# Kernel tuning notes

Hardware: AMD Instinct MI355X
Metric: run time of the kernel (lower is better)

Reference implementation:

```python
"""One inference step of a hybrid decoder layer stack (Hymba-style parallel head groups).

Each layer: RMSNorm -> single combined input projection whose columns are partitioned
between two parallel head groups reading the same normalised input:
  A) Griffin RG-LRU recurrent group (12 heads x 128): gelu gate branch * RG-LRU(conv4(x_a))
  B) short gated convolution group (8 channel groups x 128): B * conv3(C * v)
Each group output gets a per-head RMSNorm; the outputs are concatenated and sent through
ONE output projection, added to the residual. Then RMSNorm -> gated MLP whose gate branch
passes a causal depthwise width-3 convolution before GeLU (ConvFFN), residual add.
A final RMSNorm closes the trunk. 16 learned meta tokens are prepended to prompt sequences.

Inputs:
  x_prompt        (BATCH, SEQ, D_MODEL)
  x_sample        (DEC_BATCH, DEC_SEQ, D_MODEL)
  state_lru_h     (DEPTH, DEC_BATCH, D_A)              RG-LRU hidden state
  state_lru_conv  (DEPTH, DEC_BATCH, CONV_A-1, D_A)    last 3 pre-conv rows of RG-LRU branch
  state_sconv     (DEPTH, DEC_BATCH, CONV_B-1, D_B)    last 2 rows of C*v (short-conv input)
  state_ffn_conv  (DEPTH, DEC_BATCH, CONV_F-1, D_FF)   last 2 up-projected gate rows of ConvFFN
  meta_tokens     (N_META, D_MODEL)
  per-layer weights stacked on a leading DEPTH axis, g_final (D_MODEL,)

Output tuple:
  y_prompt            (BATCH, SEQ, D_MODEL)
  y_sample            (DEC_BATCH, DEC_SEQ, D_MODEL)
  new_p_lru_h         (DEPTH, BATCH, D_A)
  new_p_lru_conv      (DEPTH, BATCH, CONV_A-1, D_A)
  new_p_sconv         (DEPTH, BATCH, CONV_B-1, D_B)
  new_p_ffn_conv      (DEPTH, BATCH, CONV_F-1, D_FF)
  new_s_lru_h         (DEPTH, DEC_BATCH, D_A)
  new_s_lru_conv      (DEPTH, DEC_BATCH, CONV_A-1, D_A)
  new_s_sconv         (DEPTH, DEC_BATCH, CONV_B-1, D_B)
  new_s_ffn_conv      (DEPTH, DEC_BATCH, CONV_F-1, D_FF)
"""
import jax, jax.numpy as jnp
from jax import lax

D_MODEL = 2048
BATCH = 4
SEQ = 2048
DEPTH = 1
DEC_BATCH = 128
DEC_SEQ = 8

N_META = 16
D_A = 1536
LRU_BLOCK = 128
N_LRU_BLOCKS = D_A // LRU_BLOCK
CONV_A = 4
LRU_C = 8.0
D_B = 1024
N_SC_GROUPS = 8
CONV_B = 3
D_MIX = D_A + D_B
D_IN = 2 * D_A + 3 * D_B
D_FF = 3 * D_MODEL
CONV_F = 3
EPS = 1e-6


def rmsnorm(x, g):
    xf = x.astype(jnp.float32)
    ms = jnp.mean(xf * xf, axis=-1, keepdims=True)
    return (xf * lax.rsqrt(ms + EPS) * g.astype(jnp.float32)).astype(x.dtype)


def group_rmsnorm(y, g, n_groups):
    shp = y.shape
    yf = y.astype(jnp.float32).reshape(shp[:-1] + (n_groups, shp[-1] // n_groups))
    ms = jnp.mean(yf * yf, axis=-1, keepdims=True)
    yn = (yf * lax.rsqrt(ms + EPS)).reshape(shp)
    return (yn * g.astype(jnp.float32)).astype(y.dtype)


def causal_dwconv(x, buf, w):
    width = w.shape[0]
    t_len = x.shape[1]
    xp = jnp.concatenate([buf.astype(x.dtype), x], axis=1)
    w = w.astype(x.dtype)
    y = xp[:, 0:t_len] * w[0]
    for k in range(1, width):
        y = y + xp[:, k:k + t_len] * w[k]
    return y, xp[:, t_len:]


def rg_lru(x, h0, w_gate_a, b_gate_a, w_gate_x, b_gate_x, lam):
    bsz, t_len, _ = x.shape
    xf = x.astype(jnp.float32)
    xb = xf.reshape(bsz, t_len, N_LRU_BLOCKS, LRU_BLOCK)
    r = jax.nn.sigmoid(jnp.einsum("btnk,nkj->btnj", xb, w_gate_a.astype(jnp.float32)).reshape(bsz, t_len, D_A)
                       + b_gate_a.astype(jnp.float32))
    i = jax.nn.sigmoid(jnp.einsum("btnk,nkj->btnj", xb, w_gate_x.astype(jnp.float32)).reshape(bsz, t_len, D_A)
                       + b_gate_x.astype(jnp.float32))
    log_a = -LRU_C * r * jax.nn.softplus(-lam.astype(jnp.float32))
    a = jnp.exp(log_a)
    u = jnp.sqrt(-jnp.expm1(2.0 * log_a)) * (i * xf)

    def step(h, au):
        a_t, u_t = au
        h = a_t * h + u_t
        return h, h

    h_last, hs = lax.scan(step, h0.astype(jnp.float32),
                          (jnp.swapaxes(a, 0, 1), jnp.swapaxes(u, 0, 1)))
    return jnp.swapaxes(hs, 0, 1), h_last


def hybrid_layer(x, st_h, st_rconv, st_sconv, st_fconv,
                 g_mix, w_in, conv_a_w, conv_a_b, w_gate_a, b_gate_a, w_gate_x, b_gate_x,
                 lru_lambda, conv_b_w, g_out_a, g_out_b, w_o, g_ffn, w_up, conv_f_w,
                 conv_f_b, w_down):
    xn = rmsnorm(x, g_mix)
    z = jnp.einsum("btd,de->bte", xn, w_in)
    xa, ga, gb, gc, vb = jnp.split(z, [D_A, 2 * D_A, 2 * D_A + D_B, 2 * D_A + 2 * D_B], axis=-1)
    xa_c, new_rconv = causal_dwconv(xa, st_rconv, conv_a_w)
    xa_c = xa_c + conv_a_b
    hs, new_h = rg_lru(xa_c, st_h, w_gate_a, b_gate_a, w_gate_x, b_gate_x, lru_lambda)
    y_a = jax.nn.gelu(ga) * hs.astype(x.dtype)
    u = gc * vb
    uc, new_sconv = causal_dwconv(u, st_sconv, conv_b_w)
    y_b = gb * uc
    y_mix = jnp.concatenate([group_rmsnorm(y_a, g_out_a, N_LRU_BLOCKS),
                             group_rmsnorm(y_b, g_out_b, N_SC_GROUPS)], axis=-1)
    x = x + jnp.einsum("bte,ed->btd", y_mix, w_o)
    xn2 = rmsnorm(x, g_ffn)
    up = jnp.einsum("btd,df->btf", xn2, w_up)
    gate, val = jnp.split(up, [D_FF], axis=-1)
    gate_c, new_fconv = causal_dwconv(gate, st_fconv, conv_f_w)
    hid = jax.nn.gelu(gate_c + conv_f_b) * val
    x = x + jnp.einsum("btf,fd->btd", hid, w_down)
    return x, new_h, new_rconv, new_sconv, new_fconv


def setup_inputs(seed: int = 0) -> dict:
    key = jax.random.key(seed)
    ks = jax.random.split(key, 32)
    f32 = jnp.float32
    L = DEPTH

    def nrm(k, shape, scale):
        return jax.random.normal(k, shape, f32) * scale

    a0 = jax.random.uniform(ks[15], (L, D_A), f32, 0.9, 0.999)
    return {
        "x_prompt": nrm(ks[0], (BATCH, SEQ, D_MODEL), 1.0),
        "x_sample": nrm(ks[1], (DEC_BATCH, DEC_SEQ, D_MODEL), 1.0),
        "state_lru_h": nrm(ks[2], (L, DEC_BATCH, D_A), 0.5),
        "state_lru_conv": nrm(ks[3], (L, DEC_BATCH, CONV_A - 1, D_A), 1.0),
        "state_sconv": nrm(ks[4], (L, DEC_BATCH, CONV_B - 1, D_B), 1.0),
        "state_ffn_conv": nrm(ks[5], (L, DEC_BATCH, CONV_F - 1, D_FF), 1.0),
        "meta_tokens": nrm(ks[6], (N_META, D_MODEL), 1.0),
        "g_mix": 1.0 + nrm(ks[7], (L, D_MODEL), 0.02),
        "w_in": nrm(ks[8], (L, D_MODEL, D_IN), D_MODEL ** -0.5),
        "conv_a_w": nrm(ks[9], (L, CONV_A, D_A), CONV_A ** -0.5),
        "conv_a_b": nrm(ks[10], (L, D_A), 0.02),
        "w_gate_a": nrm(ks[11], (L, N_LRU_BLOCKS, LRU_BLOCK, LRU_BLOCK), LRU_BLOCK ** -0.5),
        "b_gate_a": nrm(ks[12], (L, D_A), 0.02),
        "w_gate_x": nrm(ks[13], (L, N_LRU_BLOCKS, LRU_BLOCK, LRU_BLOCK), LRU_BLOCK ** -0.5),
        "b_gate_x": nrm(ks[14], (L, D_A), 0.02),
        "lru_lambda": jnp.log(a0) - jnp.log1p(-a0),
        "conv_b_w": nrm(ks[16], (L, CONV_B, D_B), CONV_B ** -0.5),
        "g_out_a": 1.0 + nrm(ks[17], (L, D_A), 0.02),
        "g_out_b": 1.0 + nrm(ks[18], (L, D_B), 0.02),
        "w_o": nrm(ks[19], (L, D_MIX, D_MODEL), D_MIX ** -0.5),
        "g_ffn": 1.0 + nrm(ks[20], (L, D_MODEL), 0.02),
        "w_up": nrm(ks[21], (L, D_MODEL, 2 * D_FF), D_MODEL ** -0.5),
        "conv_f_w": nrm(ks[22], (L, CONV_F, D_FF), CONV_F ** -0.5),
        "conv_f_b": nrm(ks[23], (L, D_FF), 0.02),
        "w_down": nrm(ks[24], (L, D_FF, D_MODEL), D_FF ** -0.5),
        "g_final": 1.0 + nrm(ks[25], (D_MODEL,), 0.02),
    }


def reference(x_prompt, x_sample, state_lru_h, state_lru_conv, state_sconv, state_ffn_conv,
              meta_tokens, g_mix, w_in, conv_a_w, conv_a_b, w_gate_a, b_gate_a, w_gate_x,
              b_gate_x, lru_lambda, conv_b_w, g_out_a, g_out_b, w_o, g_ffn, w_up, conv_f_w,
              conv_f_b, w_down, g_final):
    dt = x_prompt.dtype
    meta = jnp.broadcast_to(meta_tokens.astype(dt)[None], (BATCH, N_META, D_MODEL))
    xp = jnp.concatenate([meta, x_prompt], axis=1)
    xs = x_sample
    zero_h = jnp.zeros((BATCH, D_A), jnp.float32)
    zero_rconv = jnp.zeros((BATCH, CONV_A - 1, D_A), dt)
    zero_sconv = jnp.zeros((BATCH, CONV_B - 1, D_B), dt)
    zero_fconv = jnp.zeros((BATCH, CONV_F - 1, D_FF), dt)

    p_h, p_rc, p_sc, p_fc = [], [], [], []
    s_h, s_rc, s_sc, s_fc = [], [], [], []
    for l in range(DEPTH):
        lw = (g_mix[l], w_in[l], conv_a_w[l], conv_a_b[l], w_gate_a[l], b_gate_a[l],
              w_gate_x[l], b_gate_x[l], lru_lambda[l], conv_b_w[l], g_out_a[l], g_out_b[l],
              w_o[l], g_ffn[l], w_up[l], conv_f_w[l], conv_f_b[l], w_down[l])
        xp, h1, rc1, sc1, fc1 = hybrid_layer(xp, zero_h, zero_rconv, zero_sconv, zero_fconv, *lw)
        xs, h2, rc2, sc2, fc2 = hybrid_layer(xs, state_lru_h[l], state_lru_conv[l],
                                             state_sconv[l], state_ffn_conv[l], *lw)
        p_h.append(h1); p_rc.append(rc1); p_sc.append(sc1); p_fc.append(fc1)
        s_h.append(h2); s_rc.append(rc2); s_sc.append(sc2); s_fc.append(fc2)

    y_prompt = rmsnorm(xp, g_final)[:, N_META:]
    y_sample = rmsnorm(xs, g_final)
    return (y_prompt, y_sample,
            jnp.stack(p_h), jnp.stack(p_rc), jnp.stack(p_sc), jnp.stack(p_fc),
            jnp.stack(s_h), jnp.stack(s_rc), jnp.stack(s_sc), jnp.stack(s_fc))
```

## Files before the change

### kernel.hip

```cpp
#include <hip/hip_runtime.h>
#include <cstdio>

#ifndef REP_MASK
#define REP_MASK 0x00
#endif
#ifndef MK_N_LAUNCHES
#define MK_N_LAUNCHES 1
#endif

#define LAS __attribute__((address_space(3)))
#define CAS __attribute__((address_space(4)))
typedef unsigned short bf16_t;
typedef short bf16x8 __attribute__((ext_vector_type(8)));
typedef float f32x4 __attribute__((ext_vector_type(4)));
typedef unsigned u32x4 __attribute__((ext_vector_type(4)));
typedef unsigned u32x2 __attribute__((ext_vector_type(2)));

constexpr int D = 2048, NMETA = 16, SEQ = 2048, TP = SEQ + NMETA, NB = 4, MPR = NB * TP;
constexpr int NS = 128, TS = 8, MSR = NS * TS, M = MPR + MSR;
constexpr int MP = 9472;
constexpr int DA = 1536, DB = 1024, DIN = 6144, DMIX = 2560, DFF = 6144, NH = 12;
constexpr float EPS = 1e-6f;
constexpr int NCH = 33;
constexpr size_t O_YP = 0, O_YS = O_YP + (size_t)NB * SEQ * D, O_PH = O_YS + (size_t)MSR * D, O_PRC = O_PH + NB * DA,
                 O_PSC = O_PRC + NB * 3 * DA, O_PFC = O_PSC + NB * 2 * DB, O_SH = O_PFC + NB * 2 * DFF, O_SRC = O_SH + NS * DA,
                 O_SSC = O_SRC + (size_t)NS * 3 * DA, O_SFC = O_SSC + (size_t)NS * 2 * DB, O_END = O_SFC + (size_t)NS * 2 * DFF;
constexpr size_t MiB = 1u << 20;
constexpr int CW_TK6 = 4096, CTL_WORDS = 4096 + 256 * 64;
constexpr int P6_SPLIT = 4, P4_SPLIT = 4, CW_TK4 = CW_TK6 + 64 * 64;
constexpr int GRID = 256;
constexpr size_t WS_WIN = 1 * MiB;
constexpr size_t WS_WO = WS_WIN + (size_t)DIN * D * 2;
constexpr size_t WS_WUP = WS_WO + (size_t)D * DMIX * 2;
constexpr size_t WS_WDN = WS_WUP + (size_t)2 * DFF * D * 2;
constexpr size_t WS_WG = WS_WDN + (size_t)D * DFF * 2;
constexpr size_t WS_XB = WS_WG + (size_t)2 * NH * 128 * 128 * 2;
constexpr size_t XB_ROWS = 9600;
constexpr size_t WS_Z = WS_XB + XB_ROWS * D * 2;
constexpr size_t WS_YM = WS_Z + (size_t)MP * DIN * 2;
constexpr size_t WS_RS1 = WS_YM + (size_t)MP * DMIX * 2;
constexpr size_t WS_SSQ = WS_RS1 + (size_t)MP * 4;
constexpr size_t WS_TOT = WS_SSQ + (size_t)MP * 32 * 4;
constexpr size_t WS_END = WS_TOT + (size_t)NB * NCH * DA * 2 * 4;

struct Params;
typedef const CAS Params& PRef;
struct Params {
    const float *x_prompt, *x_sample, *st_h, *st_rc, *st_sc, *st_fc, *meta, *g_mix, *w_in, *conv_a_w, *conv_a_b, *w_gate_a, *b_gate_a,
        *w_gate_x, *b_gate_x, *lam, *conv_b_w, *g_out_a, *g_out_b, *w_o, *g_ffn, *w_up, *conv_f_w, *conv_f_b, *w_down, *g_final;
    float* out; unsigned char* ws; int ph_lo, ph_hi;
};

__device__ __forceinline__ unsigned cvt_pk_bf16(float lo, float hi) { unsigned r; asm volatile("v_cvt_pk_bf16_f32 %0, %1, %2" : "=v"(r) : "v"(lo), "v"(hi)); return r; }
__device__ __forceinline__ float bf_lo(unsigned w) { return __builtin_bit_cast(float, w << 16); }
__device__ __forceinline__ float bf_hi(unsigned w) { return __builtin_bit_cast(float, w & 0xffff0000u); }
__device__ __forceinline__ void unpack8(const u32x4 w, float (&f)[8]) { f[0] = bf_lo(w.x); f[1] = bf_hi(w.x); f[2] = bf_lo(w.y); f[3] = bf_hi(w.y); f[4] = bf_lo(w.z); f[5] = bf_hi(w.z); f[6] = bf_lo(w.w); f[7] = bf_hi(w.w); }
__device__ __forceinline__ u32x4 pack8(const float (&f)[8]) { u32x4 w; w.x = cvt_pk_bf16(f[0], f[1]); w.y = cvt_pk_bf16(f[2], f[3]); w.z = cvt_pk_bf16(f[4], f[5]); w.w = cvt_pk_bf16(f[6], f[7]); return w; }
__device__ __forceinline__ float wave_sum(float v) {
#pragma unroll
    for (int o = 1; o < 64; o <<= 1) v += __shfl_xor(v, o);
    return v;
}
__device__ __forceinline__ float sum16(float v) {
    v += __shfl_xor(v, 1); v += __shfl_xor(v, 2); v += __shfl_xor(v, 4); v += __shfl_xor(v, 8); return v;
}
__device__ __forceinline__ float sigmoidf_(float x) { return __builtin_amdgcn_rcpf(1.0f + __expf(-x)); }
__device__ __forceinline__ float gelu_tanh(float x) {
    constexpr float K1 = -2.0f * 0.7978845608028654f * 1.4426950408889634f, K2 = K1 * 0.044715f;
    const float t = x * __builtin_fmaf(x * x, K2, K1);
    return x * __builtin_amdgcn_rcpf(1.0f + __builtin_amdgcn_exp2f(t));
}
__device__ __forceinline__ int opaque_tid() { int t = threadIdx.x; asm volatile("" : "+v"(t)); return t; }
typedef float f32x2 __attribute__((ext_vector_type(2)));
__device__ __forceinline__ f32x2 gelu_mul2(f32x2 g, f32x2 v) {
    constexpr float K1 = -2.0f * 0.7978845608028654f * 1.4426950408889634f, K2 = K1 * 0.044715f;
    const f32x2 t = g * ((g * g) * K2 + K1);
// ... 420 lines not shown
#pragma unroll
    for (int i = 0; i < 32; ++i) v[i] = src[(size_t)(2 * i) * N];
#pragma unroll
    for (int i = 0; i < 32; ++i) scr[(2 * i + (lane >> 5)) * 33 + (lane & 31)] = v[i];
    asm volatile("s_waitcnt lgkmcnt(0)" ::: "memory");
    int rbase = n0;
    if (mode == 1) { const int bj = n0 >= DFF ? 1 : 0, f = n0 - bj * DFF; rbase = 256 * (f >> 7) + 128 * bj + (f & 96); }
    const int c = lane & 7;
    f32x4 ks0 = (f32x4){1.f, 1.f, 1.f, 1.f}, ks1 = ks0;
    if (kscale) { ks0 = *(const f32x4*)(kscale + k0 + 8 * c); ks1 = *(const f32x4*)(kscale + k0 + 8 * c + 4); }
#pragma unroll
    for (int j = 0; j < 4; ++j) { const int n = (lane >> 3) + 8 * j; const LAS float* sp = scr + (8 * c) * 33 + n;
        u32x4 o; o.x = cvt_pk_bf16(sp[0 * 33] * ks0[0], sp[1 * 33] * ks0[1]); o.y = cvt_pk_bf16(sp[2 * 33] * ks0[2], sp[3 * 33] * ks0[3]);
        o.z = cvt_pk_bf16(sp[4 * 33] * ks1[0], sp[5 * 33] * ks1[1]); o.w = cvt_pk_bf16(sp[6 * 33] * ks1[2], sp[7 * 33] * ks1[3]);
        *(u32x4*)(WT + (size_t)(rbase + (mode == 2 ? n : invperm32(n))) * K + k0 + 8 * c) = o; }
    asm volatile("s_waitcnt lgkmcnt(0)" ::: "memory");
}
constexpr int I_IN = (D / 64) * (DIN / 32), I_O = (DMIX / 64) * (D / 32), I_UP = (D / 64) * (2 * DFF / 32), I_DN = (DFF / 64) * (D / 32), I_G = 2 * NH * 8;
constexpr int IT_O = I_IN, IT_UP = IT_O + I_O, IT_DN = IT_UP + I_UP, IT_G = IT_DN + I_DN, IT_END = IT_G + I_G;
__device__ __forceinline__ void convert_items(PRef p, LAS unsigned char* lds, int rank, int nwaves, int lo, int hi) {
    const int tid_ = opaque_tid(), lane = tid_ & 63, wave = tid_ >> 6;
    unsigned char* ws = p.ws;
    LAS float* scr = (LAS float*)(lds + wave * 16384);
    for (int it = lo + rank; it < hi; it += nwaves) {
        int r = it;
        if (r < I_IN) { p0_transpose_item(p.w_in, D, DIN, p.g_mix, (bf16_t*)(ws + WS_WIN), 0, scr, r, lane); continue; } r -= I_IN;
        if (r < I_O) { p0_transpose_item(p.w_o, DMIX, D, nullptr, (bf16_t*)(ws + WS_WO), 0, scr, r, lane); continue; } r -= I_O;
        if (r < I_UP) { p0_transpose_item(p.w_up, D, 2 * DFF, p.g_ffn, (bf16_t*)(ws + WS_WUP), 1, scr, r, lane); continue; } r -= I_UP;
        if (r < I_DN) { p0_transpose_item(p.w_down, DFF, D, nullptr, (bf16_t*)(ws + WS_WDN), 0, scr, r, lane); continue; } r -= I_DN;
        { const int mat = r >> 3, sub = r & 7, gsel = mat / NH, n = mat % NH;
          p0_transpose_item((gsel ? p.w_gate_x : p.w_gate_a) + (size_t)n * 128 * 128, 128, 128, nullptr, (bf16_t*)(ws + WS_WG) + (size_t)mat * 128 * 128, 0, scr, sub, lane); }
    }
}
constexpr int P1_TAIL_WG0 = (888 % 256), P4_TAIL_WG0 = (296 % 256) * P4_SPLIT, MIX_IDLE_WG0 = 228, IT_S1 = IT_O + 10600, IT_S2 = IT_S1 + 1600, IT_S3 = IT_S2 + 1600;
__device__ __forceinline__ void phase0(PRef p, LAS unsigned char* lds, int G) {
    const int tid = opaque_tid(), lane = tid & 63, wave = tid >> 6;
    unsigned char* ws = p.ws;
    const int gw = blockIdx.x * 8 + wave, NGW = G * 8;
    convert_items(p, lds, gw, NGW, 0, IT_O);
    convert_items(p, lds, gw, NGW, IT_G, IT_END);
    { bf16_t* xb = (bf16_t*)(ws + WS_XB) + (size_t)16 * D; float* rstd1 = (float*)(ws + WS_RS1);
      for (int m = gw; m < M; m += NGW) {
          const f32x4* xr = (const f32x4*)x_row_ptr(p.x_prompt, p.x_sample, p.meta, m) + lane;
          f32x4 v[8]; float s = 0.f;
#pragma unroll
          for (int j = 0; j < 8; ++j) { v[j] = xr[64 * j]; s += (v[j][0] * v[j][0] + v[j][1] * v[j][1]) + (v[j][2] * v[j][2] + v[j][3] * v[j][3]); }
          s = wave_sum(s);
          if (lane == 0) rstd1[m] = __builtin_amdgcn_rsqf(s * (1.0f / D) + EPS);
          u32x2* o = (u32x2*)(xb + (size_t)m * D) + lane;
#pragma unroll
          for (int j = 0; j < 8; ++j) { u32x2 w; w.x = cvt_pk_bf16(v[j][0], v[j][1]); w.y = cvt_pk_bf16(v[j][2], v[j][3]); o[64 * j] = w; }
      } }
}

__device__ __forceinline__ void branch_b(PRef p, int G) {
    const bf16_t* z = (const bf16_t*)(p.ws + WS_Z); bf16_t* ym = (bf16_t*)(p.ws + WS_YM);
    const int total = (M / 4) * 128;
    for (int idx = blockIdx.x * 512 + opaque_tid(); idx < total; idx += G * 512) {
        const int m0 = (idx >> 7) * 4, g = idx & 127, ch = 8 * g;
        int is_s, seq, t0; row_decode(m0, is_s, seq, t0);
        u32x4 rc[6], rv[6], rg[4];
#pragma unroll
        for (int k = 0; k < 6; ++k) {
            const int mm = (t0 - 2 + k >= 0) ? m0 - 2 + k : m0;
            rc[k] = *(const u32x4*)(z + (size_t)mm * DIN + 4096 + ch); rv[k] = *(const u32x4*)(z + (size_t)mm * DIN + 5120 + ch);
        }
#pragma unroll
// ... 10 lines not shown
        if (t0 == 0) {
#pragma unroll
            for (int k = 0; k < 2; ++k) {
                f32x4 a = (f32x4){0.f, 0.f, 0.f, 0.f}, b = a;
                if (is_s) { const float* sp = p.st_sc + ((size_t)seq * 2 + k) * DB + ch; a = *(const f32x4*)sp; b = *(const f32x4*)(sp + 4); }
#pragma unroll
                for (int e = 0; e < 4; ++e) { u[k][e] = a[e]; u[k][4 + e] = b[e]; }
            }
        }
        const int T = is_s ? TS : TP;
#pragma unroll
        for (int k = 0; k < 4; ++k) {
            float gb[8]; unpack8(rg[k], gb);
            float y[8]; float ss = 0.f;
#pragma unroll
            for (int e = 0; e < 8; ++e) {
                const float uc = (e < 4 ? w0a[e & 3] : w0b[e & 3]) * u[k][e] + (e < 4 ? w1a[e & 3] : w1b[e & 3]) * u[k + 1][e] + (e < 4 ? w2a[e & 3] : w2b[e & 3]) * u[k + 2][e];
                y[e] = gb[e] * uc; ss += y[e] * y[e];
            }
            ss = sum16(ss);
            const float rn = __builtin_amdgcn_rsqf(ss * (1.0f / 128.0f) + EPS);
#pragma unroll
            for (int e = 0; e < 8; ++e) y[e] = y[e] * rn * (e < 4 ? goa[e & 3] : gob[e & 3]);
            *(u32x4*)(ym + (size_t)(m0 + k) * DMIX + DA + ch) = pack8(y);
            const int t = t0 + k;
            if (t >= T - 2) { float* so = p.out + (is_s ? O_SSC : O_PSC) + ((size_t)seq * 2 + (t - (T - 2))) * DB + ch;
                *(f32x4*)so = (f32x4){u[k + 2][0], u[k + 2][1], u[k + 2][2], u[k + 2][3]}; *(f32x4*)(so + 4) = (f32x4){u[k + 2][4], u[k + 2][5], u[k + 2][6], u[k + 2][7]}; }
        }
    }
}

constexpr int LW_STRIDE = 272, L_WA = 0, L_WX = 128 * LW_STRIDE, L_CT = 2 * 128 * LW_STRIDE, L_LRU_END = L_CT + 9 * 128 * 4;
static_assert(L_LRU_END <= 131072, "mixer LDS");
constexpr int LRU_WG_PER_HEAD = 19, LRU_NSEG = 33, LRU_PITEMS = NB * LRU_NSEG, LRU_SITEMS = MSR / 64;
static_assert(LRU_WG_PER_HEAD * 8 >= LRU_PITEMS + LRU_SITEMS, "waves per head");

template <int CTRL, int BANK> __device__ __forceinline__ float dppfb(float old, float src) {
    return __builtin_bit_cast(float, __builtin_amdgcn_update_dpp(__builtin_bit_cast(int, old), __builtin_bit_cast(int, src), CTRL, 0xF, BANK, false));
}
__device__ __forceinline__ float bcast15(float x, int lane) {
    return __builtin_bit_cast(float, __builtin_amdgcn_ds_bpermute(((lane & 48) | 15) << 2, __builtin_bit_cast(int, x)));
}
__device__ __forceinline__ void scan16(float& P, float& S) {
    float Sd, Pd;
    Sd = dppf<0x111>(0.f, S); Pd = dppf<0x111>(1.f, P); S = __builtin_fmaf(P, Sd, S); P *= Pd;
    Sd = dppf<0x112>(0.f, S); Pd = dppf<0x112>(1.f, P); S = __builtin_fmaf(P, Sd, S); P *= Pd;
    Sd = dppf<0x114>(0.f, S); Pd = dppf<0x114>(1.f, P); S = __builtin_fmaf(P, Sd, S); P *= Pd;
    Sd = dppf<0x118>(0.f, S); Pd = dppf<0x118>(1.f, P); S = __builtin_fmaf(P, Sd, S); P *= Pd;
}
__device__ __forceinline__ void scan16x2(float& P1, float& S1, float& P2, float& S2) {
    asm volatile(
        "s_nop 1\n\t"
        "v_fmac_f32_dpp %1, %1, %0 row_shr:1 row_mask:0xf bank_mask:0xf bound_ctrl:1\n\t"
        "v_fmac_f32_dpp %3, %3, %2 row_shr:1 row_mask:0xf bank_mask:0xf bound_ctrl:1\n\t"
        "v_mul_f32_dpp %0, %0, %0 row_shr:1 row_mask:0xf bank_mask:0xf\n\t"
        "v_mul_f32_dpp %2, %2, %2 row_shr:1 row_mask:0xf bank_mask:0xf\n\t"
        "v_fmac_f32_dpp %1, %1, %0 row_shr:2 row_mask:0xf bank_mask:0xf bound_ctrl:1\n\t"
        "v_fmac_f32_dpp %3, %3, %2 row_shr:2 row_mask:0xf bank_mask:0xf bound_ctrl:1\n\t"
        "v_mul_f32_dpp %0, %0, %0 row_shr:2 row_mask:0xf bank_mask:0xf\n\t"
        "v_mul_f32_dpp %2, %2, %2 row_shr:2 row_mask:0xf bank_mask:0xf\n\t"
        "v_fmac_f32_dpp %1, %1, %0 row_shr:4 row_mask:0xf bank_mask:0xf bound_ctrl:1\n\t"
        "v_fmac_f32_dpp %3, %3, %2 row_shr:4 row_mask:0xf bank_mask:0xf bound_ctrl:1\n\t"
        "v_mul_f32_dpp %0, %0, %0 row_shr:4 row_mask:0xf bank_mask:0xf\n\t"
        "v_mul_f32_dpp %2, %2, %2 row_shr:4 row_mask:0xf bank_mask:0xf\n\t"
        "v_fmac_f32_dpp %1, %1, %0 row_shr:8 row_mask:0xf bank_mask:0xf bound_ctrl:1\n\t"
        "v_fmac_f32_dpp %3, %3, %2 row_shr:8 row_mask:0xf bank_mask:0xf bound_ctrl:1\n\t"
        "v_mul_f32_dpp %0, %0, %0 row_shr:8 row_mask:0xf bank_mask:0xf\n\t"
        "v_mul_f32_dpp %2, %2, %2 row_shr:8 row_mask:0xf bank_mask:0xf\n\t"
        "s_nop 0"
        : "+v"(P1), "+v"(S1), "+v"(P2), "+v"(S2));
}
__device__ __forceinline__ void scan8(float& P, float& S, int t) {
    float Sd, Pd;
    Sd = dppf<0x111>(0.f, S); Pd = dppf<0x111>(1.f, P); if (t < 1) { Sd = 0.f; Pd = 1.f; } S = __builtin_fmaf(P, Sd, S); P *= Pd;
    Sd = dppf<0x112>(0.f, S); Pd = dppf<0x112>(1.f, P); if (t < 2) { Sd = 0.f; Pd = 1.f; } S = __builtin_fmaf(P, Sd, S); P *= Pd;
    Sd = dppfb<0x114, 0xA>(0.f, S); Pd = dppfb<0x114, 0xA>(1.f, P); S = __builtin_fmaf(P, Sd, S); P *= Pd;
}

template <int PASS, bool IS_S>
__device__ __forceinline__ void lru_wave_item(PRef p, LAS unsigned char* lds, int n, int b, int seg) {
    const int lane = opaque_tid() & 63, fr = lane & 15, fq = lane >> 4;
    const bf16_t* z = (const bf16_t*)(p.ws + WS_Z);
    bf16_t* ym = (bf16_t*)(p.ws + WS_YM);
    float* tot = (float*)(p.ws + WS_TOT);
    const LAS float* CT = (const LAS float*)(lds + L_CT) + 8 * fq;
    const int gch = n * 128 + 8 * fq;
    const int r0 = IS_S ? MPR + b * 64 : b * TP + seg * 64;
    const int nblk = IS_S ? 4 : (seg == LRU_NSEG - 1 ? 1 : 4);
    float hin[4][8], Pt[4][8];
    u32x4 prevx[4];
#pragma unroll
    for (int ks = 0; ks < 4; ++ks) {
#pragma unroll
        for (int e = 0; e < 8; ++e) { hin[ks][e] = 0.f; Pt[ks][e] = 1.f; }
        prevx[ks] = (u32x4){0u, 0u, 0u, 0u};
    }
    if constexpr (!IS_S) {
        if (seg > 0) {
#pragma unroll
            for (int ks = 0; ks < 4; ++ks) prevx[ks] = *(const u32x4*)(z + (size_t)(r0 - 16 + fr) * DIN + gch + 32 * ks);
            if constexpr (PASS == 2) {
#pragma unroll 1
                for (int round = 0; round < 2; ++round) {
                    const int s = 16 * round + fr;
                    if (16 * round >= seg) break;
                    const bool have = s < seg;
                    const float* tp = tot + ((size_t)(b * LRU_NSEG + (have ? s : 0)) * 2) * DA + gch;
#pragma unroll
                    for (int ks = 0; ks < 4; ++ks) {
                        const f32x4 P0 = *(const f32x4*)(tp + 32 * ks), P1 = *(const f32x4*)(tp + 32 * ks + 4), S0 = *(const f32x4*)(tp + DA + 32 * ks), S1 = *(const f32x4*)(tp + DA + 32 * ks + 4);
#pragma unroll
                        for (int e = 0; e < 8; e += 2) {
                            float Pa = have ? (e < 4 ? P0[e & 3] : P1[e & 3]) : 1.f, Sa = have ? (e < 4 ? S0[e & 3] : S1[e & 3]) : 0.f;
                            float Pb = have ? (e < 4 ? P0[(e + 1) & 3] : P1[(e + 1) & 3]) : 1.f, Sb = have ? (e < 4 ? S0[(e + 1) & 3] : S1[(e + 1) & 3]) : 0.f;
                            scan16x2(Pa, Sa, Pb, Sb);
                            hin[ks][e] = __builtin_fmaf(bcast15(Pa, lane), hin[ks][e], bcast15(Sa, lane));
                            hin[ks][e + 1] = __builtin_fmaf(bcast15(Pb, lane), hin[ks][e + 1], bcast15(Sb, lane));
                        }
                    }
                }
            }
        }
    }
    u32x4 xnext[4];
#pragma unroll
    for (int ks = 0; ks < 4; ++ks) xnext[ks] = *(const u32x4*)(z + (size_t)(r0 + fr) * DIN + gch + 32 * ks);
#pragma unroll 1
    for (int blk = 0; blk < nblk; ++blk) {
        const int r = r0 + 16 * blk + fr;
        const int t8 = fr & 7, sq = (r - MPR) >> 3;
        u32x4 x4[4], g4[4];
#pragma unroll
        for (int ks = 0; ks < 4; ++ks) { x4[ks] = xnext[ks]; if constexpr (PASS == 2) g4[ks] = *(const u32x4*)(z + (size_t)r * DIN + DA + gch + 32 * ks); }
        { const int rn_ = (blk + 1 < nblk) ? r + 16 : r;
#pragma unroll
          for (int ks = 0; ks < 4; ++ks) xnext[ks] = *(const u32x4*)(z + (size_t)rn_ * DIN + gch + 32 * ks); }
        float xc[4][8];
        bf16x8 bfrag[4];
#pragma unroll
        for (int ks = 0; ks < 4; ++ks) {
            float xf[8]; unpack8(x4[ks], xf);
            const f32x4 w0a = *(const LAS f32x4*)(CT + 0 * 128 + 32 * ks), w0b = *(const LAS f32x4*)(CT + 0 * 128 + 32 * ks + 4);
            const f32x4 w1a = *(const LAS f32x4*)(CT + 1 * 128 + 32 * ks), w1b = *(const LAS f32x4*)(CT + 1 * 128 + 32 * ks + 4);
            const f32x4 w2a = *(const LAS f32x4*)(CT + 2 * 128 + 32 * ks), w2b = *(const LAS f32x4*)(CT + 2 * 128 + 32 * ks + 4);
            const f32x4 w3a = *(const LAS f32x4*)(CT + 3 * 128 + 32 * ks), w3b = *(const LAS f32x4*)(CT + 3 * 128 + 32 * ks + 4);
            const f32x4 cba = *(const LAS f32x4*)(CT + 4 * 128 + 32 * ks), cbb = *(const LAS f32x4*)(CT + 4 * 128 + 32 * ks + 4);
            if constexpr (IS_S) {
                const float* sp = p.st_rc + (size_t)sq * 3 * DA + gch + 32 * ks;
                const f32x4 b0a = *(const f32x4*)sp, b0b = *(const f32x4*)(sp + 4), b1a = *(const f32x4*)(sp + DA), b1b = *(const f32x4*)(sp + DA + 4), b2a = *(const f32x4*)(sp + 2 * DA), b2b = *(const f32x4*)(sp + 2 * DA + 4);
#pragma unroll
                for (int e = 0; e < 8; ++e) {
                    const float bb0 = e < 4 ? b0a[e & 3] : b0b[e & 3], bb1 = e < 4 ? b1a[e & 3] : b1b[e & 3], bb2 = e < 4 ? b2a[e & 3] : b2b[e & 3];
                    const float s1 = dppf<0x111>(0.f, xf[e]), s2 = dppf<0x112>(0.f, xf[e]), s3 = dppf<0x113>(0.f, xf[e]);
                    const float x1 = t8 >= 1 ? s1 : bb2;
                    const float x2 = t8 >= 2 ? s2 : (t8 == 1 ? bb2 : bb1);
                    const float x3 = t8 >= 3 ? s3 : (t8 == 2 ? bb2 : (t8 == 1 ? bb1 : bb0));
                    const float w0 = e < 4 ? w0a[e & 3] : w0b[e & 3], w1 = e < 4 ? w1a[e & 3] : w1b[e & 3], w2 = e < 4 ? w2a[e & 3] : w2b[e & 3], w3 = e < 4 ? w3a[e & 3] : w3b[e & 3];
                    xc[ks][e] = (e < 4 ? cba[e & 3] : cbb[e & 3]) + w3 * xf[e] + w2 * x1 + w1 * x2 + w0 * x3;
                }
            } else {
                float pf[8]; unpack8(prevx[ks], pf);
#pragma unroll
                for (int e = 0; e < 8; e += 2) {
                    f32x2 x0, x1, x2, x3;
#pragma unroll
                    for (int q = 0; q < 2; ++q) {
                        x0[q] = xf[e + q];
                        x1[q] = dppf<0x111>(dppf<0x121>(0.f, pf[e + q]), xf[e + q]);
                        x2[q] = dppf<0x112>(dppf<0x122>(0.f, pf[e + q]), xf[e + q]);
                        x3[q] = dppf<0x113>(dppf<0x123>(0.f, pf[e + q]), xf[e + q]);
                    }
                    const int c = e & 3;
                    const f32x2 w0 = e < 4 ? (f32x2){w0a[c], w0a[c + 1]} : (f32x2){w0b[c], w0b[c + 1]}, w1 = e < 4 ? (f32x2){w1a[c], w1a[c + 1]} : (f32x2){w1b[c], w1b[c + 1]};
                    const f32x2 w2 = e < 4 ? (f32x2){w2a[c], w2a[c + 1]} : (f32x2){w2b[c], w2b[c + 1]}, w3 = e < 4 ? (f32x2){w3a[c], w3a[c + 1]} : (f32x2){w3b[c], w3b[c + 1]};
                    const f32x2 cbv = e < 4 ? (f32x2){cba[c], cba[c + 1]} : (f32x2){cbb[c], cbb[c + 1]};
                    const f32x2 r = cbv + w3 * x0 + w2 * x1 + w1 * x2 + w0 * x3;
                    xc[ks][e] = r.x; xc[ks][e + 1] = r.y;
                }
                prevx[ks] = x4[ks];
            }
            bfrag[ks] = __builtin_bit_cast(bf16x8, pack8(xc[ks]));
        }
        f32x4 aa[8], ax[8];
#pragma unroll
        for (int nb = 0; nb < 8; ++nb) { aa[nb] = (f32x4){0.f, 0.f, 0.f, 0.f}; ax[nb] = (f32x4){0.f, 0.f, 0.f, 0.f}; }
#pragma unroll
        for (int ks = 0; ks < 4; ++ks)
#pragma unroll
            for (int nb = 0; nb < 8; ++nb) {
                const bf16x8 wa = *(const LAS bf16x8*)(lds + L_WA + (16 * nb + fr) * LW_STRIDE + (32 * ks + 8 * fq) * 2);
                const bf16x8 wx = *(const LAS bf16x8*)(lds + L_WX + (16 * nb + fr) * LW_STRIDE + (32 * ks + 8 * fq) * 2);
                aa[nb] = __builtin_amdgcn_mfma_f32_16x16x32_bf16(wa, bfrag[ks], aa[nb], 0, 0, 0);
                ax[nb] = __builtin_amdgcn_mfma_f32_16x16x32_bf16(wx, bfrag[ks], ax[nb], 0, 0, 0);
            }
        float y[4][8]; float ss = 0.f;
#pragma unroll
        for (int ks = 0; ks < 4; ++ks) {
            const f32x4 bga0 = *(const LAS f32x4*)(CT + 5 * 128 + 32 * ks), bga1 = *(const LAS f32x4*)(CT + 5 * 128 + 32 * ks + 4);
            const f32x4 bgx0 = *(const LAS f32x4*)(CT + 6 * 128 + 32 * ks), bgx1 = *(const LAS f32x4*)(CT + 6 * 128 + 32 * ks + 4);
            const f32x4 sp0 = *(const LAS f32x4*)(CT + 7 * 128 + 32 * ks), sp1 = *(const LAS f32x4*)(CT + 7 * 128 + 32 * ks + 4);
            float gav[8];
            if constexpr (PASS == 2) unpack8(g4[ks], gav);
            f32x4 h0a, h0b;
            if constexpr (IS_S) { const float* hp = p.st_h + (size_t)sq * DA + gch + 32 * ks; h0a = *(const f32x4*)hp; h0b = *(const f32x4*)(hp + 4); }
            float hv[8], Pv[8], Sv[8];
#pragma unroll
            for (int e = 0; e < 8; e += 2) {
                const int nb = 2 * ks + (e >> 2), rg = e & 3;
                const f32x2 ba = e < 4 ? (f32x2){bga0[rg], bga0[rg + 1]} : (f32x2){bga1[rg], bga1[rg + 1]}, bx = e < 4 ? (f32x2){bgx0[rg], bgx0[rg + 1]} : (f32x2){bgx1[rg], bgx1[rg + 1]};
                const f32x2 spv = e < 4 ? (f32x2){sp0[rg], sp0[rg + 1]} : (f32x2){sp1[rg], sp1[rg + 1]};
                const f32x2 ta = (f32x2){aa[nb][rg], aa[nb][rg + 1]} * -1.4426950408889634f + ba, tx = (f32x2){ax[nb][rg], ax[nb][rg + 1]} * -1.4426950408889634f + bx;
                f32x2 ea, ex; ea.x = __builtin_amdgcn_exp2f(ta.x); ea.y = __builtin_amdgcn_exp2f(ta.y); ex.x = __builtin_amdgcn_exp2f(tx.x); ex.y = __builtin_amdgcn_exp2f(tx.y);
                ea = ea + 1.0f; ex = ex + 1.0f;
                f32x2 rr, ii; rr.x = __builtin_amdgcn_rcpf(ea.x); rr.y = __builtin_amdgcn_rcpf(ea.y); ii.x = __builtin_amdgcn_rcpf(ex.x); ii.y = __builtin_amdgcn_rcpf(ex.y);
                const f32x2 la = rr * spv;
                f32x2 a; a.x = __builtin_amdgcn_exp2f(la.x); a.y = __builtin_amdgcn_exp2f(la.y);
                const f32x2 om = 1.0f - a * a;
                f32x2 sq; sq.x = __builtin_amdgcn_sqrtf(om.x > 0.f ? om.x : 0.f); sq.y = __builtin_amdgcn_sqrtf(om.y > 0.f ? om.y : 0.f);
                const f32x2 uu = sq * (ii * (f32x2){xc[ks][e], xc[ks][e + 1]});
                Pv[e] = a.x; Pv[e + 1] = a.y; Sv[e] = uu.x; Sv[e + 1] = uu.y;
            }
            if constexpr (IS_S) {
#pragma unroll
                for (int e = 0; e < 8; ++e) { scan8(Pv[e], Sv[e], t8); hv[e] = __builtin_fmaf(Pv[e], e < 4 ? h0a[e & 3] : h0b[e & 3], Sv[e]); }
            } else {
#pragma unroll
                for (int e = 0; e < 8; e += 2) scan16x2(Pv[e], Sv[e], Pv[e + 1], Sv[e + 1]);
#pragma unroll
                for (int e = 0; e < 8; ++e) {
                    hv[e] = __builtin_fmaf(Pv[e], hin[ks][e], Sv[e]);
                    hin[ks][e] = bcast15(hv[e], lane);
                    if constexpr (PASS == 1) Pt[ks][e] *= bcast15(Pv[e], lane);
                }
            }
            if constexpr (PASS == 2) {
#pragma unroll
                for (int e = 0; e < 8; e += 2) { const f32x2 yy = gelu_mul2((f32x2){gav[e], gav[e + 1]}, (f32x2){hv[e], hv[e + 1]}); y[ks][e] = yy.x; y[ks][e + 1] = yy.y; ss += yy.x * yy.x + yy.y * yy.y; }
            }
            if constexpr (PASS == 2) {
                if (IS_S ? (t8 == 7) : (seg == LRU_NSEG - 1 && fr == 15)) {
                    float* ho = p.out + (IS_S ? O_SH + (size_t)sq * DA : O_PH + (size_t)b * DA) + gch + 32 * ks;
                    *(f32x4*)ho = (f32x4){hv[0], hv[1], hv[2], hv[3]}; *(f32x4*)(ho + 4) = (f32x4){hv[4], hv[5], hv[6], hv[7]};
                }
            }
        }
        if constexpr (PASS == 2) {
            ss += __shfl_xor(ss, 16); ss += __shfl_xor(ss, 32);
            const float rn = __builtin_amdgcn_rsqf(ss * (1.0f / 128.0f) + EPS);
#pragma unroll
            for (int ks = 0; ks < 4; ++ks) {
                const f32x4 g0 = *(const LAS f32x4*)(CT + 8 * 128 + 32 * ks), g1 = *(const LAS f32x4*)(CT + 8 * 128 + 32 * ks + 4);
                float o[8];
#pragma unroll
                for (int e = 0; e < 8; ++e) o[e] = y[ks][e] * rn * (e < 4 ? g0[e & 3] : g1[e & 3]);
                *(u32x4*)(ym + (size_t)r * DMIX + gch + 32 * ks) = pack8(o);
            }
        }
    }
    if constexpr (PASS == 1 && !IS_S) {
        if (fr == 0) {
            float* tp = tot + ((size_t)(b * LRU_NSEG + seg) * 2) * DA + gch;
#pragma unroll
            for (int ks = 0; ks < 4; ++ks) {
                *(f32x4*)(tp + 32 * ks) = (f32x4){Pt[ks][0], Pt[ks][1], Pt[ks][2], Pt[ks][3]}; *(f32x4*)(tp + 32 * ks + 4) = (f32x4){Pt[ks][4], Pt[ks][5], Pt[ks][6], Pt[ks][7]};
                *(f32x4*)(tp + DA + 32 * ks) = (f32x4){hin[ks][0], hin[ks][1], hin[ks][2], hin[ks][3]}; *(f32x4*)(tp + DA + 32 * ks + 4) = (f32x4){hin[ks][4], hin[ks][5], hin[ks][6], hin[ks][7]};
            }
        }
    }
}
template <int PASS>
__device__ __forceinline__ void mixer_phase(PRef p, LAS unsigned char* lds, int G) {
    const int tid = opaque_tid(), wave = __builtin_amdgcn_readfirstlane(tid >> 6);
    for (int v = blockIdx.x; v < NH * LRU_WG_PER_HEAD; v += G) {
        const int n = v / LRU_WG_PER_HEAD;
        __syncthreads();
        if (!(PASS == 2 && G == GRID && p.ph_lo <= 2))
        {
            const bf16_t* wg = (const bf16_t*)(p.ws + WS_WG);
            for (int i = tid; i < 2 * 128 * 16; i += 512) { const int g = i >> 11, row = (i >> 4) & 127, c16 = i & 15;
                *(LAS u32x4*)(lds + g * L_WX + row * LW_STRIDE + c16 * 16) = *(const u32x4*)(wg + (((size_t)g * NH + n) * 128 + row) * 128 + c16 * 8); }
            LAS float* CTw = (LAS float*)(lds + L_CT);
            for (int i = tid; i < 9 * 128; i += 512) { const int k = i >> 7, c = i & 127, ch = n * 128 + c;
                float vv;
                if (k < 4) vv = p.conv_a_w[k * DA + ch]; else if (k == 4) vv = p.conv_a_b[ch]; else if (k == 5) vv = -1.4426950408889634f * p.b_gate_a[ch]; else if (k == 6) vv = -1.4426950408889634f * p.b_gate_x[ch];
                else if (k == 7) vv = -8.0f * 1.4426950408889634f * log1pf(__expf(-p.lam[ch])); else vv = p.g_out_a[ch];
                CTw[i] = vv; }
        }
        __syncthreads();
        const int wi = (v % LRU_WG_PER_HEAD) * 8 + wave;
        if (wi < LRU_PITEMS) lru_wave_item<PASS, false>(p, lds, n, wi / LRU_NSEG, wi % LRU_NSEG);
        else if (PASS == 2 && wi < LRU_PITEMS + LRU_SITEMS) lru_wave_item<PASS, true>(p, lds, n, wi - LRU_PITEMS, 0);
    }
    if (G == 256 && (int)blockIdx.x >= MIX_IDLE_WG0) convert_items(p, lds, ((int)blockIdx.x - MIX_IDLE_WG0) * 8 + wave, (G - MIX_IDLE_WG0) * 8, PASS == 1 ? IT_S1 : IT_S2, PASS == 1 ? IT_S2 : IT_S3);
    if (PASS == 1) { branch_b(p, G); if ((REP_MASK >> 11) & 1) branch_b(p, G); }
}

__device__ __forceinline__ void final_phase(PRef p, int G) {
    const int tid_ = opaque_tid(), lane = tid_ & 63, gw = blockIdx.x * 8 + (tid_ >> 6), NGW = G * 8;
    const bf16_t* x2b = (const bf16_t*)(p.ws + WS_YM);
    f32x4 gf[8];
#pragma unroll
    for (int j = 0; j < 8; ++j) gf[j] = ((const f32x4*)p.g_final)[lane + 64 * j];
    for (int o = gw; o < NB * SEQ + MSR; o += NGW) {
        const int r = o < NB * SEQ ? (o / SEQ) * TP + NMETA + (o % SEQ) : MPR + (o - NB * SEQ);
        const u32x2* xr = (const u32x2*)(x2b + (size_t)r * D) + lane;
        f32x4 v[8]; float s = 0.f;
#pragma unroll
        for (int j = 0; j < 8; ++j) { const u32x2 w = xr[64 * j]; v[j] = (f32x4){bf_lo(w.x), bf_hi(w.x), bf_lo(w.y), bf_hi(w.y)};
            s += (v[j][0] * v[j][0] + v[j][1] * v[j][1]) + (v[j][2] * v[j][2] + v[j][3] * v[j][3]); }
        s = wave_sum(s);
        const float rs = __builtin_amdgcn_rsqf(s * (1.0f / D) + EPS);
        f32x4* yo = (f32x4*)(p.out + (size_t)o * D) + lane;
#pragma unroll
        for (int j = 0; j < 8; ++j) yo[64 * j] = v[j] * rs * gf[j];
    }
}

#define XB_TMO      128
#define XB_XCNT(j)  (256  + 64 * (j))
#define XB_XSUB(j)  (1280 + 64 * (j))
#define XB_XGEN(j)  (2304 + 64 * (j))
#define XB_TOP      3328
#define XB_TOPGEN   3392
#define XCD_BAR_WORDS 3456
#define XB_SPIN_CAP (1u << 18)
__device__ __forceinline__ unsigned xb_ld(unsigned* p)              { return __hip_atomic_load(p, __ATOMIC_RELAXED, __HIP_MEMORY_SCOPE_AGENT); }
// ... 146 lines not shown
```

Baseline: 1.031 ms.

## Cache LRU decay and input in pass 1; lighten pass 2 with finish-only scan

Pass 1 of the RG-LRU now writes the per-step log-decay and scaled input (bf16) for prompt rows to new workspace buffers. Pass 2 then uses a lighter finish kernel that only rescans these values with the carried-in segment totals, instead of redoing the conv, the gate GEMMs and the sigmoids. The sample-batch items move fully into pass 1 in smaller blocks, and the idle workgroups in each pass are reassigned to weight-conversion work with a rebalanced item split. In exchange it adds extra HBM traffic for the new buffers and rounds the cached decay and input values to bf16.

```diff
diff --git a/kernel.hip b/kernel.hip
--- a/kernel.hip
+++ b/kernel.hip
@@ -41,7 +41,9 @@
 constexpr size_t WS_RS1 = WS_YM + (size_t)MP * DMIX * 2;
 constexpr size_t WS_SSQ = WS_RS1 + (size_t)MP * 4;
 constexpr size_t WS_TOT = WS_SSQ + (size_t)MP * 32 * 4;
-constexpr size_t WS_END = WS_TOT + (size_t)NB * NCH * DA * 2 * 4;
+constexpr size_t WS_LA = WS_TOT + (size_t)NB * NCH * DA * 2 * 4;
+constexpr size_t WS_UU = WS_LA + (size_t)MPR * DA * 2;
+constexpr size_t WS_END = WS_UU + (size_t)MPR * DA * 2;
 
 struct Params;
 typedef const CAS Params& PRef;
@@ -528,7 +530,7 @@
           p0_transpose_item((gsel ? p.w_gate_x : p.w_gate_a) + (size_t)n * 128 * 128, 128, 128, nullptr, (bf16_t*)(ws + WS_WG) + (size_t)mat * 128 * 128, 0, scr, sub, lane); }
     }
 }
-constexpr int P1_TAIL_WG0 = (888 % 256), P4_TAIL_WG0 = (296 % 256) * P4_SPLIT, MIX_IDLE_WG0 = 228, IT_S1 = IT_O + 10600, IT_S2 = IT_S1 + 1600, IT_S3 = IT_S2 + 1600;
+constexpr int P1_TAIL_WG0 = (888 % 256), P4_TAIL_WG0 = (296 % 256) * P4_SPLIT, IT_S1 = IT_O + 10600, IT_S2 = IT_S1 + 300, IT_S3 = IT_S2 + 2400;
 __device__ __forceinline__ void phase0(PRef p, LAS unsigned char* lds, int G) {
     const int tid = opaque_tid(), lane = tid & 63, wave = tid >> 6;
     unsigned char* ws = p.ws;
@@ -605,7 +607,8 @@
 
 constexpr int LW_STRIDE = 272, L_WA = 0, L_WX = 128 * LW_STRIDE, L_CT = 2 * 128 * LW_STRIDE, L_LRU_END = L_CT + 9 * 128 * 4;
 static_assert(L_LRU_END <= 131072, "mixer LDS");
-constexpr int LRU_WG_PER_HEAD = 19, LRU_NSEG = 33, LRU_PITEMS = NB * LRU_NSEG, LRU_SITEMS = MSR / 64;
+constexpr int LRU_WG_PER_HEAD = 21, LRU_NSEG = 33, LRU_PITEMS = NB * LRU_NSEG, LRU_SBLK = 2, LRU_SITEMS = MSR / (16 * LRU_SBLK);
+constexpr int LRU_IDLE_J0 = (LRU_PITEMS + 7) / 8;
 static_assert(LRU_WG_PER_HEAD * 8 >= LRU_PITEMS + LRU_SITEMS, "waves per head");
 
 template <int CTRL, int BANK> __device__ __forceinline__ float dppfb(float old, float src) {
@@ -658,8 +661,8 @@
     float* tot = (float*)(p.ws + WS_TOT);
     const LAS float* CT = (const LAS float*)(lds + L_CT) + 8 * fq;
     const int gch = n * 128 + 8 * fq;
-    const int r0 = IS_S ? MPR + b * 64 : b * TP + seg * 64;
-    const int nblk = IS_S ? 4 : (seg == LRU_NSEG - 1 ? 1 : 4);
+    const int r0 = IS_S ? MPR + b * (16 * LRU_SBLK) : b * TP + seg * 64;
+    const int nblk = IS_S ? LRU_SBLK : (seg == LRU_NSEG - 1 ? 1 : 4);
     float hin[4][8], Pt[4][8];
     u32x4 prevx[4];
 #pragma unroll
@@ -696,16 +699,19 @@
         }
     }
     u32x4 xnext[4];
-#pragma unroll
-    for (int ks = 0; ks < 4; ++ks) xnext[ks] = *(const u32x4*)(z + (size_t)(r0 + fr) * DIN + gch + 32 * ks);
+    if constexpr (!IS_S) {
+#pragma unroll
+        for (int ks = 0; ks < 4; ++ks) xnext[ks] = *(const u32x4*)(z + (size_t)(r0 + fr) * DIN + gch + 32 * ks);
+    }
 #pragma unroll 1
     for (int blk = 0; blk < nblk; ++blk) {
         const int r = r0 + 16 * blk + fr;
         const int t8 = fr & 7, sq = (r - MPR) >> 3;
         u32x4 x4[4], g4[4];
 #pragma unroll
-        for (int ks = 0; ks < 4; ++ks) { x4[ks] = xnext[ks]; if constexpr (PASS == 2) g4[ks] = *(const u32x4*)(z + (size_t)r * DIN + DA + gch + 32 * ks); }
-        { const int rn_ = (blk + 1 < nblk) ? r + 16 : r;
+        for (int ks = 0; ks < 4; ++ks) { if constexpr (IS_S) x4[ks] = *(const u32x4*)(z + (size_t)r * DIN + gch + 32 * ks); else x4[ks] = xnext[ks];
+            if constexpr (PASS == 2) g4[ks] = *(const u32x4*)(z + (size_t)r * DIN + DA + gch + 32 * ks); }
+        if constexpr (!IS_S) { const int rn_ = (blk + 1 < nblk) ? r + 16 : r;
 #pragma unroll
           for (int ks = 0; ks < 4; ++ks) xnext[ks] = *(const u32x4*)(z + (size_t)rn_ * DIN + gch + 32 * ks); }
         float xc[4][8];
@@ -753,6 +759,7 @@
                 prevx[ks] = x4[ks];
             }
             bfrag[ks] = __builtin_bit_cast(bf16x8, pack8(xc[ks]));
+            if constexpr (IS_S) __builtin_amdgcn_sched_barrier(0);
         }
         f32x4 aa[8], ax[8];
 #pragma unroll
@@ -776,7 +783,7 @@
             if constexpr (PASS == 2) unpack8(g4[ks], gav);
             f32x4 h0a, h0b;
             if constexpr (IS_S) { const float* hp = p.st_h + (size_t)sq * DA + gch + 32 * ks; h0a = *(const f32x4*)hp; h0b = *(const f32x4*)(hp + 4); }
-            float hv[8], Pv[8], Sv[8];
+            float hv[8], Pv[8], Sv[8], lav[8];
 #pragma unroll
             for (int e = 0; e < 8; e += 2) {
                 const int nb = 2 * ks + (e >> 2), rg = e & 3;
@@ -791,7 +798,11 @@
                 const f32x2 om = 1.0f - a * a;
                 f32x2 sq; sq.x = __builtin_amdgcn_sqrtf(om.x > 0.f ? om.x : 0.f); sq.y = __builtin_amdgcn_sqrtf(om.y > 0.f ? om.y : 0.f);
                 const f32x2 uu = sq * (ii * (f32x2){xc[ks][e], xc[ks][e + 1]});
-                Pv[e] = a.x; Pv[e + 1] = a.y; Sv[e] = uu.x; Sv[e + 1] = uu.y;
+                Pv[e] = a.x; Pv[e + 1] = a.y; Sv[e] = uu.x; Sv[e + 1] = uu.y; lav[e] = la.x; lav[e + 1] = la.y;
+            }
+            if constexpr (PASS == 1 && !IS_S) {
+                *(u32x4*)((bf16_t*)(p.ws + WS_LA) + (size_t)r * DA + gch + 32 * ks) = pack8(lav);
+                *(u32x4*)((bf16_t*)(p.ws + WS_UU) + (size_t)r * DA + gch + 32 * ks) = pack8(Sv);
             }
             if constexpr (IS_S) {
 #pragma unroll
@@ -841,11 +852,94 @@
         }
     }
 }
+
+__device__ __forceinline__ void lru_finish_item(PRef p, LAS unsigned char* lds, int n, int b, int seg) {
+    const int lane = opaque_tid() & 63, fr = lane & 15, fq = lane >> 4;
+    const bf16_t* z = (const bf16_t*)(p.ws + WS_Z);
+    const bf16_t* lab = (const bf16_t*)(p.ws + WS_LA); const bf16_t* uub = (const bf16_t*)(p.ws + WS_UU);
+    bf16_t* ym = (bf16_t*)(p.ws + WS_YM);
+    const float* tot = (const float*)(p.ws + WS_TOT);
+    const LAS float* CT = (const LAS float*)(lds + L_CT) + 8 * fq;
+    const int gch = n * 128 + 8 * fq;
+    const int r0 = b * TP + seg * 64;
+    const int nblk = seg == LRU_NSEG - 1 ? 1 : 4;
+    float hin[4][8];
+#pragma unroll
+    for (int ks = 0; ks < 4; ++ks)
+#pragma unroll
+        for (int e = 0; e < 8; ++e) hin[ks][e] = 0.f;
+    u32x4 ln[4], un[4], gn[4];
+#pragma unroll
+    for (int ks = 0; ks < 4; ++ks) { ln[ks] = *(const u32x4*)(lab + (size_t)(r0 + fr) * DA + gch + 32 * ks); un[ks] = *(const u32x4*)(uub + (size_t)(r0 + fr) * DA + gch + 32 * ks);
+        gn[ks] = *(const u32x4*)(z + (size_t)(r0 + fr) * DIN + DA + gch + 32 * ks); }
+    if (seg > 0) {
+#pragma unroll 1
+        for (int round = 0; round < 2; ++round) {
+            const int s = 16 * round + fr;
+            if (16 * round >= seg) break;
+            const bool have = s < seg;
+            const float* tp = tot + ((size_t)(b * LRU_NSEG + (have ? s : 0)) * 2) * DA + gch;
+#pragma unroll
+            for (int ks = 0; ks < 4; ++ks) {
+                const f32x4 P0 = *(const f32x4*)(tp + 32 * ks), P1 = *(const f32x4*)(tp + 32 * ks + 4), S0 = *(const f32x4*)(tp + DA + 32 * ks), S1 = *(const f32x4*)(tp + DA + 32 * ks + 4);
+#pragma unroll
+                for (int e = 0; e < 8; e += 2) {
+                    float Pa = have ? (e < 4 ? P0[e & 3] : P1[e & 3]) : 1.f, Sa = have ? (e < 4 ? S0[e & 3] : S1[e & 3]) : 0.f;
+                    float Pb = have ? (e < 4 ? P0[(e + 1) & 3] : P1[(e + 1) & 3]) : 1.f, Sb = have ? (e < 4 ? S0[(e + 1) & 3] : S1[(e + 1) & 3]) : 0.f;
+                    scan16x2(Pa, Sa, Pb, Sb);
+                    hin[ks][e] = __builtin_fmaf(bcast15(Pa, lane), hin[ks][e], bcast15(Sa, lane));
+                    hin[ks][e + 1] = __builtin_fmaf(bcast15(Pb, lane), hin[ks][e + 1], bcast15(Sb, lane));
+                }
+            }
+        }
+    }
+#pragma unroll 1
+    for (int blk = 0; blk < nblk; ++blk) {
+        const int r = r0 + 16 * blk + fr;
+        u32x4 l4[4], u4[4], g4[4];
+#pragma unroll
+        for (int ks = 0; ks < 4; ++ks) { l4[ks] = ln[ks]; u4[ks] = un[ks]; g4[ks] = gn[ks]; }
+        { const int rn_ = (blk + 1 < nblk) ? r + 16 : r;
+#pragma unroll
+          for (int ks = 0; ks < 4; ++ks) { ln[ks] = *(const u32x4*)(lab + (size_t)rn_ * DA + gch + 32 * ks); un[ks] = *(const u32x4*)(uub + (size_t)rn_ * DA + gch + 32 * ks);
+              gn[ks] = *(const u32x4*)(z + (size_t)rn_ * DIN + DA + gch + 32 * ks); } }
+        float y[4][8]; float ss = 0.f;
+#pragma unroll
+        for (int ks = 0; ks < 4; ++ks) {
+            float Pv[8], Sv[8], gav[8], hv[8];
+            unpack8(l4[ks], Pv); unpack8(u4[ks], Sv); unpack8(g4[ks], gav);
+#pragma unroll
+            for (int e = 0; e < 8; ++e) Pv[e] = __builtin_amdgcn_exp2f(Pv[e]);
+#pragma unroll
+            for (int e = 0; e < 8; e += 2) scan16x2(Pv[e], Sv[e], Pv[e + 1], Sv[e + 1]);
+#pragma unroll
+            for (int e = 0; e < 8; ++e) { hv[e] = __builtin_fmaf(Pv[e], hin[ks][e], Sv[e]); hin[ks][e] = bcast15(hv[e], lane); }
+#pragma unroll
+            for (int e = 0; e < 8; e += 2) { const f32x2 yy = gelu_mul2((f32x2){gav[e], gav[e + 1]}, (f32x2){hv[e], hv[e + 1]}); y[ks][e] = yy.x; y[ks][e + 1] = yy.y; ss += yy.x * yy.x + yy.y * yy.y; }
+            if (seg == LRU_NSEG - 1 && fr == 15) {
+                float* ho = p.out + O_PH + (size_t)b * DA + gch + 32 * ks;
+                *(f32x4*)ho = (f32x4){hv[0], hv[1], hv[2], hv[3]}; *(f32x4*)(ho + 4) = (f32x4){hv[4], hv[5], hv[6], hv[7]};
+            }
+        }
+        ss += __shfl_xor(ss, 16); ss += __shfl_xor(ss, 32);
+        const float rn = __builtin_amdgcn_rsqf(ss * (1.0f / 128.0f) + EPS);
+#pragma unroll
+        for (int ks = 0; ks < 4; ++ks) {
+            const f32x4 g0 = *(const LAS f32x4*)(CT + 8 * 128 + 32 * ks), g1 = *(const LAS f32x4*)(CT + 8 * 128 + 32 * ks + 4);
+            float o[8];
+#pragma unroll
+            for (int e = 0; e < 8; ++e) o[e] = y[ks][e] * rn * (e < 4 ? g0[e & 3] : g1[e & 3]);
+            *(u32x4*)(ym + (size_t)r * DMIX + gch + 32 * ks) = pack8(o);
+        }
+    }
+}
 template <int PASS>
 __device__ __forceinline__ void mixer_phase(PRef p, LAS unsigned char* lds, int G) {
     const int tid = opaque_tid(), wave = __builtin_amdgcn_readfirstlane(tid >> 6);
-    for (int v = blockIdx.x; v < NH * LRU_WG_PER_HEAD; v += G) {
-        const int n = v / LRU_WG_PER_HEAD;
+    static_assert(NH * LRU_WG_PER_HEAD <= GRID, "one head group per workgroup");
+    const int v = blockIdx.x, n = v / LRU_WG_PER_HEAD, jg = v % LRU_WG_PER_HEAD;
+    const bool lru_wg = v < NH * LRU_WG_PER_HEAD && (PASS == 1 || jg < LRU_IDLE_J0);
+    if (lru_wg) {
         __syncthreads();
         if (!(PASS == 2 && G == GRID && p.ph_lo <= 2))
         {
@@ -860,11 +954,14 @@
                 CTw[i] = vv; }
         }
         __syncthreads();
-        const int wi = (v % LRU_WG_PER_HEAD) * 8 + wave;
-        if (wi < LRU_PITEMS) lru_wave_item<PASS, false>(p, lds, n, wi / LRU_NSEG, wi % LRU_NSEG);
-        else if (PASS == 2 && wi < LRU_PITEMS + LRU_SITEMS) lru_wave_item<PASS, true>(p, lds, n, wi - LRU_PITEMS, 0);
-    }
-    if (G == 256 && (int)blockIdx.x >= MIX_IDLE_WG0) convert_items(p, lds, ((int)blockIdx.x - MIX_IDLE_WG0) * 8 + wave, (G - MIX_IDLE_WG0) * 8, PASS == 1 ? IT_S1 : IT_S2, PASS == 1 ? IT_S2 : IT_S3);
+        const int wi = jg * 8 + wave;
+        if (wi < LRU_PITEMS) { if constexpr (PASS == 1) lru_wave_item<1, false>(p, lds, n, wi / LRU_NSEG, wi % LRU_NSEG); else lru_finish_item(p, lds, n, wi / LRU_NSEG, wi % LRU_NSEG); }
+        else if (PASS == 1 && wi < LRU_PITEMS + LRU_SITEMS) lru_wave_item<2, true>(p, lds, n, wi - LRU_PITEMS, 0);
+    } else if (G == GRID) {
+        constexpr int NIDLE1 = GRID - NH * LRU_WG_PER_HEAD, PER_HEAD = LRU_WG_PER_HEAD - LRU_IDLE_J0, NIDLE2 = NIDLE1 + NH * PER_HEAD;
+        const int idx = v >= NH * LRU_WG_PER_HEAD ? v - NH * LRU_WG_PER_HEAD : NIDLE1 + n * PER_HEAD + (jg - LRU_IDLE_J0);
+        convert_items(p, lds, idx * 8 + wave, (PASS == 1 ? NIDLE1 : NIDLE2) * 8, PASS == 1 ? IT_S1 : IT_S2, PASS == 1 ? IT_S2 : IT_S3);
+    }
     if (PASS == 1) { branch_b(p, G); if ((REP_MASK >> 11) & 1) branch_b(p, G); }
 }
 
```

Measured after the change: 1.020 ms. Within noise of the previous version (-1.0%).
